# Optimization experiments

Hardware: AMD Instinct MI355X
Metric: run time of the kernel (lower is better)

## Reference

```python
import jax, jax.numpy as jnp
from jax import lax

D_MODEL = 2048
BATCH = 1
SEQ = 16384
DEPTH = 1

HEAD_DIM = 128
ROPE_THETA = 10000.0
Q_BLOCK = 128
LN_EPS = 1e-5
DEEPNORM_ALPHA = (2 * DEPTH) ** 0.25
DEEPNORM_BETA = (8 * DEPTH) ** -0.25
FFN_HIDDEN = 256 * ((8 * D_MODEL // 3 + 255) // 256)

NSA_HEADS = 8
NSA_KV_GROUPS = 2
NSA_HPG = NSA_HEADS // NSA_KV_GROUPS
CMP_BLOCK = 32
CMP_STRIDE = 16
CMP_HIDDEN = 2 * HEAD_DIM
SEL_BLOCK = 64
SEL_TOPK = 16
WIN = 512

DIL_PATTERNS = ((128, 1), (512, 4), (2048, 16))
N_DIL = len(DIL_PATTERNS)
DIL_HPG = 4
DIL_HEADS = N_DIL * DIL_HPG

NSA_Q_W = NSA_HEADS * HEAD_DIM
NSA_KV_W = NSA_KV_GROUPS * HEAD_DIM
NSA_GATE_W = NSA_HEADS * 3
DIL_W = DIL_HEADS * HEAD_DIM
IN_SIZES = (NSA_Q_W, NSA_KV_W, NSA_KV_W, NSA_KV_W, NSA_KV_W, NSA_KV_W, NSA_KV_W, NSA_GATE_W,
            DIL_W, DIL_W, DIL_W, D_MODEL, D_MODEL)
IN_WIDTH = sum(IN_SIZES)
BRANCH_A_W = NSA_HEADS * HEAD_DIM
BRANCH_B_W = DIL_HPG * HEAD_DIM


def _layer_norm(x, g, b):
    xf = x.astype(jnp.float32)
    mu = jnp.mean(xf, -1, keepdims=True)
    var = jnp.mean(jnp.square(xf - mu), -1, keepdims=True)
    y = (xf - mu) * lax.rsqrt(var + LN_EPS) * g.astype(jnp.float32) + b.astype(jnp.float32)
    return y.astype(x.dtype)


def _swiglu(x, w_gate, w_up, w_down):
    return (jax.nn.silu(x @ w_gate) * (x @ w_up)) @ w_down


def _rope(x):
    s = x.shape[-2]
    inv = ROPE_THETA ** (-jnp.arange(0, HEAD_DIM, 2, dtype=jnp.float32) / HEAD_DIM)
    ang = jnp.arange(s, dtype=jnp.float32)[:, None] * inv[None, :]
    cos, sin = jnp.cos(ang), jnp.sin(ang)
    x1, x2 = jnp.split(x.astype(jnp.float32), 2, axis=-1)
    return jnp.concatenate([x1 * cos - x2 * sin, x2 * cos + x1 * sin], -1).astype(x.dtype)


def _masked_softmax(s, mask):
    s = jnp.where(mask, s, -jnp.inf)
    m = jnp.max(s, -1, keepdims=True)
    m = jnp.where(jnp.isfinite(m), m, 0.0)
    e = jnp.exp(s - m)
    d = jnp.sum(e, -1, keepdims=True)
    return e / jnp.where(d > 0, d, 1.0)


def _compress(t, pos, w1, w2):
    s = t.shape[2]
    n_cmp = (s - CMP_BLOCK) // CMP_STRIDE + 1
    idx = jnp.arange(n_cmp)[:, None] * CMP_STRIDE + jnp.arange(CMP_BLOCK)[None, :]
    blk = t[:, :, idx] + pos.astype(t.dtype)
    blk = blk.reshape(blk.shape[:3] + (CMP_BLOCK * HEAD_DIM,))
    return jax.nn.gelu(blk @ w1) @ w2


def _nsa(q, k_cmp, v_cmp, k_slc, v_slc, k_win, v_win, gate_logits,
         ck_pos, ck_w1, ck_w2, cv_pos, cv_w1, cv_w2):
    b, _, s, _ = q.shape
    G, HPG, dh = NSA_KV_GROUPS, NSA_HPG, HEAD_DIM
    scale = dh ** -0.5
    q_plain = q.reshape(b, G, HPG, s, dh)
    q_rot = _rope(q).reshape(b, G, HPG, s, dh)
    kc = _compress(k_cmp, ck_pos, ck_w1, ck_w2)
    vc = _compress(v_cmp, cv_pos, cv_w1, cv_w2)
    n_cmp = kc.shape[2]
    n_sel = s // SEL_BLOCK
    top = min(SEL_TOPK, n_sel)
    cmp_end = jnp.arange(n_cmp) * CMP_STRIDE + CMP_BLOCK - 1
    c0 = jnp.arange(n_cmp) * CMP_STRIDE
    s0 = jnp.arange(n_sel) * SEL_BLOCK
    overlap = jnp.clip(jnp.minimum(c0[:, None] + CMP_BLOCK, s0[None, :] + SEL_BLOCK)
                       - jnp.maximum(c0[:, None], s0[None, :]), 0)
    cmp_to_sel = overlap.astype(jnp.float32) / CMP_STRIDE
    ks = _rope(k_slc).reshape(b, G, n_sel, SEL_BLOCK, dh)
    vs = v_slc.reshape(b, G, n_sel, SEL_BLOCK, dh)
    pad = ((0, 0), (0, 0), (WIN, 0), (0, 0))
    kw = jnp.pad(_rope(k_win), pad)
    vw = jnp.pad(v_win, pad)
    gates = jax.nn.sigmoid(gate_logits.astype(jnp.float32)).reshape(b, s, G, HPG, 3).transpose(0, 2, 3, 1, 4)
    bi = jnp.arange(b)[:, None, None, None]
    gi = jnp.arange(G)[None, :, None, None]
    blk_id = jnp.arange(n_sel)

    def block(i):
        start = i * Q_BLOCK
        t = start + jnp.arange(Q_BLOCK)
        qc = lax.dynamic_slice_in_dim(q_plain, start, Q_BLOCK, axis=3)
        qr = lax.dynamic_slice_in_dim(q_rot, start, Q_BLOCK, axis=3)
        sc = jnp.einsum('bghqd,bgnd->bghqn', qc, kc).astype(jnp.float32) * scale
        pc = _masked_softmax(sc, cmp_end[None, :] <= t[:, None])
        o_cmp = jnp.einsum('bghqn,bgnd->bghqd', pc.astype(vc.dtype), vc)
        imp = jnp.einsum('bghqn,nj->bgqj', pc, cmp_to_sel)
        cur = t // SEL_BLOCK
        valid = blk_id[None, :] <= cur[:, None]
        forced = (blk_id[None, :] == 0) | (blk_id[None, :] == cur[:, None]) | (blk_id[None, :] == cur[:, None] - 1)
        imp = jnp.where(valid, jnp.where(forced, jnp.inf, imp), -jnp.inf)
        _, top_idx = lax.top_k(imp, top)
        k_sel = ks[bi, gi, top_idx].reshape(b, G, Q_BLOCK, top * SEL_BLOCK, dh)
        v_sel = vs[bi, gi, top_idx].reshape(b, G, Q_BLOCK, top * SEL_BLOCK, dh)
        kpos = (top_idx[..., None] * SEL_BLOCK + jnp.arange(SEL_BLOCK)).reshape(b, G, Q_BLOCK, top * SEL_BLOCK)
        sel_mask = kpos <= t[:, None]
        ssl = jnp.einsum('bghqd,bgqkd->bghqk', qr, k_sel).astype(jnp.float32) * scale
        ps = _masked_softmax(ssl, sel_mask[:, :, None])
        o_slc = jnp.einsum('bghqk,bgqkd->bghqd', ps.astype(v_sel.dtype), v_sel)
        kwb = lax.dynamic_slice_in_dim(kw, start, Q_BLOCK + WIN, axis=2)
        vwb = lax.dynamic_slice_in_dim(vw, start, Q_BLOCK + WIN, axis=2)
        wpos = start - WIN + jnp.arange(Q_BLOCK + WIN)
        wmask = (wpos[None, :] >= 0) & (wpos[None, :] <= t[:, None]) & (wpos[None, :] > t[:, None] - WIN)
        sw = jnp.einsum('bghqd,bgkd->bghqk', qr, kwb).astype(jnp.float32) * scale
        pw = _masked_softmax(sw, wmask)
        o_win = jnp.einsum('bghqk,bgkd->bghqd', pw.astype(vwb.dtype), vwb)
        g = lax.dynamic_slice_in_dim(gates, start, Q_BLOCK, axis=3)
        o = g[..., 0:1] * o_cmp + g[..., 1:2] * o_slc + g[..., 2:3] * o_win
        return o.astype(q.dtype)

    out = lax.map(block, jnp.arange(s // Q_BLOCK))
    return out.transpose(1, 0, 4, 2, 3, 5).reshape(b, s, NSA_HEADS * dh)


def _dilated(q, k, v):
    b, _, s, dh = q.shape
    scale = dh ** -0.5
    qg = q.reshape(b, N_DIL, DIL_HPG, s, dh)
    kg = k.reshape(b, N_DIL, DIL_HPG, s, dh)
    vg = v.reshape(b, N_DIL, DIL_HPG, s, dh)

    def block(i):
        start = i * Q_BLOCK
        t = start + jnp.arange(Q_BLOCK)
        qb = lax.dynamic_slice_in_dim(qg, start, Q_BLOCK, axis=3)
        outs, lses = [], []
        for gidx, (win, dil) in enumerate(DIL_PATTERNS):
            n_keys = win // dil + 1
            kpos = t[:, None] - dil * jnp.arange(n_keys)[None, :]
            idx = jnp.maximum(kpos, 0)
            kk = kg[:, gidx][:, :, idx]
            vv = vg[:, gidx][:, :, idx]
            sc = jnp.einsum('bhqd,bhqkd->bhqk', qb[:, gidx], kk).astype(jnp.float32) * scale
            sc = jnp.where(kpos >= 0, sc, -jnp.inf)
            lse = jax.nn.logsumexp(sc, axis=-1)
            p = jnp.exp(sc - lse[..., None])
            outs.append(jnp.einsum('bhqk,bhqkd->bhqd', p.astype(vv.dtype), vv).astype(jnp.float32))
            lses.append(lse)
        w = jax.nn.softmax(jnp.stack(lses), axis=0)
        o = jnp.sum(w[..., None] * jnp.stack(outs), axis=0)
        return o.astype(q.dtype)

    out = lax.map(block, jnp.arange(s // Q_BLOCK))
    return out.transpose(1, 0, 3, 2, 4).reshape(b, s, DIL_HPG * dh)


def _mixer(h, w_in, ck_pos, ck_w1, ck_w2, cv_pos, cv_w1, cv_w2, w_branch_a, w_branch_b, w_o):
    b, s, _ = h.shape
    proj = h @ w_in
    points, acc = [], 0
    for size in IN_SIZES[:-1]:
        acc += size
        points.append(acc)
    (q_a, kc, vc, ksl, vsl, kwn, vwn, g_nsa, q_b, k_b, v_b, g_a, g_b) = jnp.split(proj, points, axis=-1)

    def heads(t, n):
        return t.reshape(b, s, n, HEAD_DIM).transpose(0, 2, 1, 3)

    y_a = _nsa(heads(q_a, NSA_HEADS), heads(kc, NSA_KV_GROUPS), heads(vc, NSA_KV_GROUPS),
               heads(ksl, NSA_KV_GROUPS), heads(vsl, NSA_KV_GROUPS), heads(kwn, NSA_KV_GROUPS),
               heads(vwn, NSA_KV_GROUPS), g_nsa, ck_pos, ck_w1, ck_w2, cv_pos, cv_w1, cv_w2) @ w_branch_a
    y_b = _dilated(_rope(heads(q_b, DIL_HEADS)), _rope(heads(k_b, DIL_HEADS)), heads(v_b, DIL_HEADS)) @ w_branch_b
    merged = jax.nn.sigmoid(g_a) * y_a + jax.nn.sigmoid(g_b) * y_b
    return merged @ w_o


def setup_inputs(seed: int = 0) -> dict:
    key = jax.random.key(seed)
    ks = jax.random.split(key, 26)
    L = DEPTH

    def nrm(k, shape, scale):
        return jax.random.normal(k, shape, jnp.float32) * scale

    def gain(k):
        return 1.0 + nrm(k, (L, D_MODEL), 0.02)

    return {
        "x": nrm(ks[0], (BATCH, SEQ, D_MODEL), 1.0),
        "ffn1_w_gate": nrm(ks[1], (L, D_MODEL, FFN_HIDDEN), D_MODEL ** -0.5),
        "ffn1_w_up": nrm(ks[2], (L, D_MODEL, FFN_HIDDEN), D_MODEL ** -0.5),
        "ffn1_w_down": nrm(ks[3], (L, FFN_HIDDEN, D_MODEL), DEEPNORM_BETA * FFN_HIDDEN ** -0.5),
        "ln_ffn1_g": gain(ks[4]),
        "ln_ffn1_b": nrm(ks[5], (L, D_MODEL), 0.02),
        "w_in": nrm(ks[6], (L, D_MODEL, IN_WIDTH), D_MODEL ** -0.5),
        "cmp_k_pos": nrm(ks[7], (L, CMP_BLOCK, HEAD_DIM), 0.1),
        "cmp_k_w1": nrm(ks[8], (L, CMP_BLOCK * HEAD_DIM, CMP_HIDDEN), (CMP_BLOCK * HEAD_DIM) ** -0.5),
        "cmp_k_w2": nrm(ks[9], (L, CMP_HIDDEN, HEAD_DIM), CMP_HIDDEN ** -0.5),
        "cmp_v_pos": nrm(ks[10], (L, CMP_BLOCK, HEAD_DIM), 0.1),
        "cmp_v_w1": nrm(ks[11], (L, CMP_BLOCK * HEAD_DIM, CMP_HIDDEN), (CMP_BLOCK * HEAD_DIM) ** -0.5),
        "cmp_v_w2": nrm(ks[12], (L, CMP_HIDDEN, HEAD_DIM), CMP_HIDDEN ** -0.5),
        "w_branch_a": nrm(ks[13], (L, BRANCH_A_W, D_MODEL), BRANCH_A_W ** -0.5),
        "w_branch_b": nrm(ks[14], (L, BRANCH_B_W, D_MODEL), BRANCH_B_W ** -0.5),
        "w_o": nrm(ks[15], (L, D_MODEL, D_MODEL), DEEPNORM_BETA * D_MODEL ** -0.5),
        "ln_mix_g": gain(ks[16]),
        "ln_mix_b": nrm(ks[17], (L, D_MODEL), 0.02),
        "ffn2_w_gate": nrm(ks[18], (L, D_MODEL, FFN_HIDDEN), D_MODEL ** -0.5),
        "ffn2_w_up": nrm(ks[19], (L, D_MODEL, FFN_HIDDEN), D_MODEL ** -0.5),
        "ffn2_w_down": nrm(ks[20], (L, FFN_HIDDEN, D_MODEL), DEEPNORM_BETA * FFN_HIDDEN ** -0.5),
        "ln_ffn2_g": gain(ks[21]),
        "ln_ffn2_b": nrm(ks[22], (L, D_MODEL), 0.02),
    }
# ... rest of the reference not shown
```

## Files before the change

kernel.hip:

```cpp
#include <hip/hip_runtime.h>
#include <hip/hip_cooperative_groups.h>
#include <cstdio>
#include <cstdint>
#include <cmath>
namespace cg = cooperative_groups;

#define LAS __attribute__((address_space(3)))
typedef unsigned short bf16_t;
typedef short bf16x8 __attribute__((ext_vector_type(8)));
typedef short s16x4 __attribute__((ext_vector_type(4)));
typedef float f32x4 __attribute__((ext_vector_type(4)));
typedef float f32x2 __attribute__((ext_vector_type(2)));
typedef unsigned u32x4 __attribute__((ext_vector_type(4)));
typedef unsigned u32x2 __attribute__((ext_vector_type(2)));

constexpr int S = 16384, DM = 2048, FF = 5632, NGU = 2 * FF, NWIN = 11520, WIN_SRC = 11288, PLD = 3072, NOLD = 1536;
constexpr float ALPHA = 1.189207115002721f;
constexpr float LN_EPS = 1e-5f;
constexpr float SL2 = 0.08838834764831845f * 1.4426950408889634f;
constexpr int PC_QA = 0, PC_KC = 1024, PC_VC = 1280, PC_QB = 1536;
constexpr size_t MiB = 1u << 20;
constexpr size_t WS_WAB = 1 * MiB, WS_WO = 13 * MiB, WS_CW1K = 21 * MiB, WS_CW1V = 23 * MiB, WS_CW2K = 25 * MiB, WS_CW2V = 25 * MiB + 65536, WS_CBIAS = 25 * MiB + 131072;
constexpr size_t WS_KC = 26 * MiB, WS_VC = 26 * MiB + 524288, WS_GN = 27 * MiB, WS_ST1 = 28 * MiB, WS_ST2 = 28 * MiB + 131072;
constexpr size_t WS_HF = 32 * MiB, WS_HB = 160 * MiB, WS_BIG = 224 * MiB;
constexpr size_t WS_GU = WS_BIG, WS_DN = WS_BIG + 44 * MiB, WS_ACT = WS_BIG + 66 * MiB;
constexpr size_t WS_KBF = WS_BIG + 96 * MiB, WS_VBF = WS_BIG + 144 * MiB;
constexpr size_t WS_PROJ = WS_BIG, WS_KSLF = WS_BIG + 192 * MiB, WS_VSLF = WS_BIG + 200 * MiB, WS_KWNF = WS_BIG + 208 * MiB, WS_VWNF = WS_BIG + 216 * MiB, WS_ROPE = WS_BIG + 224 * MiB;
constexpr size_t WS_WIN = 466 * MiB, WS_NSAOUT = 466 * MiB, WS_END = 514 * MiB;

constexpr int VROW = 288, VBUF_BYTES = 32 * VROW;
constexpr int IMP_LD = 260;
constexpr int OUT_OFF = VBUF_BYTES + 4 * IMP_LD * 4 + 256 + 512;
constexpr int WAVE_LDS = OUT_OFF + 4096;
constexpr int LDS_BYTES = 147456;
static_assert(8 * WAVE_LDS + 32 <= LDS_BYTES && 131072 <= LDS_BYTES, "LDS map");

typedef __bf16 bf16x2_t __attribute__((ext_vector_type(2)));
__device__ __forceinline__ unsigned cvt_pk_bf16(float lo, float hi) { f32x2 v = {lo, hi}; bf16x2_t b = __builtin_convertvector(v, bf16x2_t); return __builtin_bit_cast(unsigned, b); }
// ... 24 lines not shown
__host__ __device__ __forceinline__ int perm32(int rho) { const int n = rho >> 4, i = rho & 15; return 8 * (i >> 2) + 4 * n + (i & 3); }
struct Unit { int pm, pn; };
struct Gemm { const bf16_t* A; const bf16_t* Bt; int M, N, K, lda, ldb; };
struct StaticOrder {
    int nM, nN, nwg, G, c;
    __device__ void init(int M, int N, int G_, int c_) { nM = M / BM; nN = N / BM; nwg = nM * nN; G = G_; c = c_; }
    __device__ bool next(int i, Unit& u) const {
        const long L = (long)i * G + c; if (L >= nwg) return false;
        int wgid = (int)L; { const int q = nwg / NXCD, r = nwg % NXCD, xcd = wgid % NXCD, off = wgid / NXCD; wgid = (xcd < r ? xcd * (q + 1) : r * (q + 1) + (xcd - r) * q) + off; }
        const int nig = WGM * nN, gid = wgid / nig, fm = gid * WGM, gsz = (nM - fm) < WGM ? (nM - fm) : WGM;
        u.pm = fm + ((wgid % nig) % gsz); u.pn = (wgid % nig) / gsz; return true;
    }
};
typedef f32x4 Acc[2][2][4][2];

template <class Epi>
__device__ __forceinline__ void gemm_phase(LAS unsigned char* lds, const Gemm g, const StaticOrder& S_, const Epi& E, const int tid) {
    const int wid = __builtin_amdgcn_readfirstlane(tid >> 6), lane = tid & 63, wr = wid >> 2, wc = wid & 3, fr = lane & 15, fq = lane >> 4;
    const int K = g.K, nt = K / BK;
    unsigned voffA[2], voffB[2];
#pragma unroll
    for (int i = 0; i < 2; ++i) { int R, C; stage_rc(tid * 16 + i * 8192, R, C); const int Rb = Epi::PERM ? ((R & ~31) + perm32(R & 31)) : R;
        voffA[i] = (unsigned)(R * g.lda + C) * 2u; voffB[i] = (unsigned)(Rb * g.ldb + C) * 2u; }
    const size_t kstep = (size_t)(BK * 2);
    const size_t hstepA = (size_t)HALF * g.lda * 2, hstepB = (size_t)HALF * g.ldb * 2;
    const size_t tstepA = 2 * hstepA, tstepB = 2 * hstepB;
    const unsigned ldsw = (unsigned)wid * 1024u;
    const int aoff = lds_byte(wr * 64 + fr, fq * 8), boff = lds_byte(wc * 32 + fr, fq * 8);
#define PG8_SA(b, h) (((b) * 2 + (h)) * HTB)
#define PG8_SB(b, h) ((4 + (b) * 2 + (h)) * HTB)
#define PG8_STAGE(bufoff, gbase, voff) do { _Pragma("unroll") for (int _i = 0; _i < 2; ++_i) \
        __builtin_amdgcn_global_load_lds((const unsigned*)((const char*)(gbase) + (voff)[_i]), (LAS unsigned*)(lds + (bufoff) + ldsw + _i * 8192), 16, 0, 0); } while (0)
#define PG8_LDA(dst, b, h) do { _Pragma("unroll") for (int m = 0; m < 4; ++m) _Pragma("unroll") for (int k = 0; k < 2; ++k) dst[m][k] = *(const LAS bf16x8*)(lds + PG8_SA(b, h) + aoff + m * 2048 + k * 1024); } while (0)
#define PG8_LDB(dst, b, h) do { _Pragma("unroll") for (int n = 0; n < 2; ++n) _Pragma("unroll") for (int k = 0; k < 2; ++k) dst[n][k] = *(const LAS bf16x8*)(lds + PG8_SB(b, h) + boff + n * 2048 + k * 1024); } while (0)
#define PG8_MMA(ai, bj, At, Bt) do { __builtin_amdgcn_s_setprio(1); _Pragma("unroll") for (int m = 0; m < 4; ++m) _Pragma("unroll") for (int n = 0; n < 2; ++n) _Pragma("unroll") for (int k = 0; k < 2; ++k) \
        acc[ai][bj][m][n] = __builtin_amdgcn_mfma_f32_16x16x32_bf16(Bt[n][k], At[m][k], acc[ai][bj][m][n], 0, 0, 0); __builtin_amdgcn_s_setprio(0); } while (0)
#define PG8_WAIT_V(n) asm volatile("s_waitcnt vmcnt(" #n ")" ::: "memory")
#define PG8_WAIT_L(n) asm volatile("s_waitcnt lgkmcnt(" #n ")" ::: "memory")
#define PG8_BAR __builtin_amdgcn_s_barrier()
#define PG8_SCHED __builtin_amdgcn_sched_barrier(0)
    Unit cur, nxt; int ui = 0;
    if (!S_.next(0, cur)) return;
    Acc acc;
#pragma unroll
    for (int a = 0; a < 2; ++a)
#pragma unroll
        for (int b = 0; b < 2; ++b)
#pragma unroll
            for (int m = 0; m < 4; ++m)
#pragma unroll
                for (int n = 0; n < 2; ++n) acc[a][b][m][n] = (f32x4){0.f, 0.f, 0.f, 0.f};
// ... 95 lines not shown
#pragma unroll
            for (int m = 0; m < 4; ++m) {
                const int row = row0 + ai * 128 + m * 16; const size_t off = (size_t)row * DM + col0;
                const f32x2 st = *(const f32x2*)(stats + 2 * (size_t)row);
#pragma unroll
                for (int bj = 0; bj < 2; ++bj)
#pragma unroll
                    for (int n = 0; n < 2; ++n) { const int co = bj * 128 + n * 16;
                        const f32x4 r = *(const f32x4*)(pre + off + co), gv = *(const f32x4*)(g + col0 + co), bv = *(const f32x4*)(beta + col0 + co);
                        const f32x4 h = (r - st.x) * st.y * gv + bv;
                        *(f32x4*)(out + off + co) = h * a + acc[ai][bj][m][n] * b; }
                if (m & 1) asm volatile("" ::: "memory");
            }
    }
};
struct EpiWin {
    static constexpr bool PERM = true;
    bf16_t* proj; bf16_t* sigg; bf16_t* gn; const float* cs; bf16_t* kslf; bf16_t* kbf;
    __device__ __forceinline__ void operator()(const pg8::Acc& acc, const pg8::Unit& u, int wr, int wc, int fr, int fq) const {
        const int tile = u.pn, row0 = u.pm * 256 + wr * 64 + fr, cw = wc * 32 + 8 * fq;
        if (tile < 28) {
            const bool rope = (tile == 6) | (tile == 8) | (tile >= 10 && tile < 22);
            const int dcol = (tile < 6 ? tile : tile - 4) * 256;
            if (!rope) {
                if (tile == 7 || tile == 9) {
                    unsigned char* VF = (unsigned char*)kslf + (tile == 7 ? (size_t)8 << 20 : (size_t)24 << 20);
#pragma unroll
                    for (int ai = 0; ai < 2; ++ai)
#pragma unroll
                        for (int m = 0; m < 4; ++m) {
                            const int row = row0 + ai * 128 + m * 16, kp = row & 31;
                            const size_t rbase = (size_t)(row >> 5) * 4096 + (size_t)(((kp >> 2) & 3) * 16) * 8 + 4 * (kp >> 4) + (kp & 3);
#pragma unroll
                            for (int bj = 0; bj < 2; ++bj) {
                                const u32x2 w = pack8_fp8(acc[ai][bj][m][0], acc[ai][bj][m][1]);
                                unsigned char* vb = VF + (size_t)bj * 512 * 4096 + rbase + (size_t)(cw >> 4) * 512 + (size_t)(cw & 15) * 8;
                                vb[0] = (unsigned char)(w.x & 0xffu); vb[8] = (unsigned char)((w.x >> 8) & 0xffu); vb[16] = (unsigned char)((w.x >> 16) & 0xffu); vb[24] = (unsigned char)(w.x >> 24);
                                vb[32] = (unsigned char)(w.y & 0xffu); vb[40] = (unsigned char)((w.y >> 8) & 0xffu); vb[48] = (unsigned char)((w.y >> 16) & 0xffu); vb[56] = (unsigned char)(w.y >> 24);
                            }
                        }
                } else if (tile >= 22) {
                    unsigned char* VB = (unsigned char*)kbf + ((size_t)48 << 20);
#pragma unroll
                    for (int ai = 0; ai < 2; ++ai)
#pragma unroll
                        for (int m = 0; m < 4; ++m) {
                            const int row = row0 + ai * 128 + m * 16;
#pragma unroll
                            for (int bj = 0; bj < 2; ++bj) {
                                const int hd = 2 * (tile - 22) + bj, sh = 2 * (hd >> 2), tp = ((row & ((1 << sh) - 1)) << (14 - sh)) + (row >> sh), kp = tp & 31;
                                const u32x2 w = pack8_fp8(acc[ai][bj][m][0], acc[ai][bj][m][1]);
                                unsigned char* vb = VB + (((size_t)hd * 512 + (tp >> 5)) * 8 + (cw >> 4)) * 512 + (size_t)(((kp >> 2) & 3) * 16 + (cw & 15)) * 8 + 4 * (kp >> 4) + (kp & 3);
                                vb[0] = (unsigned char)(w.x & 0xffu); vb[8] = (unsigned char)((w.x >> 8) & 0xffu); vb[16] = (unsigned char)((w.x >> 16) & 0xffu); vb[24] = (unsigned char)(w.x >> 24);
                                vb[32] = (unsigned char)(w.y & 0xffu); vb[40] = (unsigned char)((w.y >> 8) & 0xffu); vb[48] = (unsigned char)((w.y >> 16) & 0xffu); vb[56] = (unsigned char)(w.y >> 24);
                            }
                        }
                } else {
// ... 98 lines not shown
    const int c = lane & 31;
    float v[32];
#pragma unroll
    for (int i = 0; i < 32; ++i) { const int kk = 2 * i + (lane >> 5); v[i] = (c < nvalid) ? W[(size_t)(k0 + kk) * ldw + scol0 + c] : 0.f; }
#pragma unroll
    for (int i = 0; i < 32; ++i) { const int kk = 2 * i + (lane >> 5); scr[kk * 33 + c] = v[i]; }
    asm volatile("s_waitcnt lgkmcnt(0)" ::: "memory");
    const int c8 = lane & 7;
#pragma unroll
    for (int j = 0; j < 4; ++j) { const int n = (lane >> 3) + 8 * j; const LAS float* s = scr + (8 * c8) * 33 + n;
        u32x4 o; o.x = cvt_pk_bf16(s[0 * 33], s[1 * 33]); o.y = cvt_pk_bf16(s[2 * 33], s[3 * 33]); o.z = cvt_pk_bf16(s[4 * 33], s[5 * 33]); o.w = cvt_pk_bf16(s[6 * 33], s[7 * 33]);
        if (FRAG) { const int c = drow0 + n, k = dk0 + 8 * c8; *(u32x4*)(WT + ((size_t)((c >> 4) * (ldt >> 5) + (k >> 5)) * 64 + ((k >> 3) & 3) * 16 + (c & 15)) * 8) = o; }
        else *(u32x4*)(WT + (size_t)(drow0 + n) * ldt + dk0 + 8 * c8) = o; }
    asm volatile("s_waitcnt lgkmcnt(0)" ::: "memory");
}
struct TrP { const float* W; int ldw, k0, scol0, nvalid; bf16_t* WT; int ldt, drow0, dk0; };
__device__ __forceinline__ void tr_load(float (&v)[32], const TrP& q, int lane) {
    const int c = lane & 31;
#pragma unroll
    for (int i = 0; i < 32; ++i) { const int kk = 2 * i + (lane >> 5); v[i] = (c < q.nvalid) ? q.W[(size_t)(q.k0 + kk) * q.ldw + q.scol0 + c] : 0.f; }
}
__device__ __forceinline__ void tr_store(const float (&v)[32], const TrP& q, LAS float* scr, int lane) {
    const int c = lane & 31;
#pragma unroll
    for (int i = 0; i < 32; ++i) { const int kk = 2 * i + (lane >> 5); scr[kk * 33 + c] = v[i]; }
    asm volatile("s_waitcnt lgkmcnt(0)" ::: "memory");
    const int c8 = lane & 7;
#pragma unroll
    for (int j = 0; j < 4; ++j) { const int n = (lane >> 3) + 8 * j; const LAS float* s = scr + (8 * c8) * 33 + n;
        u32x4 o; o.x = cvt_pk_bf16(s[0 * 33], s[1 * 33]); o.y = cvt_pk_bf16(s[2 * 33], s[3 * 33]); o.z = cvt_pk_bf16(s[4 * 33], s[5 * 33]); o.w = cvt_pk_bf16(s[6 * 33], s[7 * 33]);
        *(u32x4*)(q.WT + (size_t)(q.drow0 + n) * q.ldt + q.dk0 + 8 * c8) = o; }
    asm volatile("s_waitcnt lgkmcnt(0)" ::: "memory");
}
template <class F>
__device__ __forceinline__ void tr_stream(int n, int gw, int ngw, const F& params, LAS float* scr, int lane) {
    int it = gw; if (it >= n) return;
    float va[32], vb[32];
    TrP pa = params(it), pb = pa; tr_load(va, pa, lane);
    for (;;) {
        const int it2 = it + ngw; const bool has2 = it2 < n;
        if (has2) { pb = params(it2); tr_load(vb, pb, lane); }
        tr_store(va, pa, scr, lane);
        if (!has2) break;
        const int it3 = it2 + ngw; const bool has3 = it3 < n;
        if (has3) { pa = params(it3); tr_load(va, pa, lane); }
        tr_store(vb, pb, scr, lane);
// ... 1 lines not shown
        it = it3;
    }
}
__device__ __forceinline__ int win_src_col(int r) {
    if (r >= WIN_SRC) return -1;
    if (r >= 11264) return 2560 + (r - 11264);
    const int tile = r >> 8; int j = r & 255;
    const bool rope = (tile == 6) | (tile == 8) | (tile >= 10 && tile < 22);
    if (rope) { const int q = j >> 6, d = j & 63; j = (q & 1) * 128 + (q >> 1) * 64 + d; }
    const int c = tile * 256 + j;
    return c < 2560 ? c : c + 24;
}
__device__ __forceinline__ void conv_ffn(const float* Wg, const float* Wu, const float* Wd, bf16_t* GU, bf16_t* DN, LAS float* scr, int gw, int ngw, int lane) {
    constexpr int I_G = 32 * 176;
    tr_stream(2 * I_G, gw, ngw, [&](int it) { const int which = it / I_G, r = it % I_G, kb = r / 176, nb = r % 176, c0 = nb * 32;
        return TrP{which ? Wu : Wg, FF, kb * 64, c0, 32, GU, DM, 256 * (c0 >> 7) + (c0 & 127) + which * 128, kb * 64}; }, scr, lane);
    tr_stream(88 * 64, gw, ngw, [&](int it) { const int kb = it / 64, nb = it % 64; return TrP{Wd, DM, kb * 64, nb * 32, 32, DN, FF, nb * 32, kb * 64}; }, scr, lane);
}
__device__ __forceinline__ void ln_rows(const float* in, float* outf, bf16_t* outb, const float* g, const float* b, int gw, int ngw, int lane, float* stats = nullptr) {
    f32x4 gv[8], bv[8];
#pragma unroll
    for (int j = 0; j < 8; ++j) { gv[j] = *(const f32x4*)(g + 4 * (lane + 64 * j)); bv[j] = *(const f32x4*)(b + 4 * (lane + 64 * j)); }
    for (int row = gw; row < S; row += ngw) {
        const float* xr = in + (size_t)row * DM; f32x4 v[8]; float s = 0.f;
#pragma unroll
        for (int j = 0; j < 8; ++j) { v[j] = *(const f32x4*)(xr + 4 * (lane + 64 * j)); s += (v[j][0] + v[j][1]) + (v[j][2] + v[j][3]); }
        const float mean = wave_sum(s) * (1.f / DM); float s2 = 0.f;
#pragma unroll
        for (int j = 0; j < 8; ++j) { v[j] = v[j] - mean; s2 += (v[j][0] * v[j][0] + v[j][1] * v[j][1]) + (v[j][2] * v[j][2] + v[j][3] * v[j][3]); }
        const float rstd = 1.f / sqrtf(wave_sum(s2) * (1.f / DM) + LN_EPS);
        if (stats && lane == 0) *(f32x2*)(stats + 2 * (size_t)row) = (f32x2){mean, rstd};
#pragma unroll
        for (int j = 0; j < 8; ++j) { const f32x4 o = v[j] * rstd * gv[j] + bv[j];
            if (outf) *(f32x4*)(outf + (size_t)row * DM + 4 * (lane + 64 * j)) = o;
            if (outb) { u32x2 w; w.x = cvt_pk_bf16(o[0], o[1]); w.y = cvt_pk_bf16(o[2], o[3]); *(u32x2*)(outb + (size_t)row * DM + 4 * (lane + 64 * j)) = w; } }
    }
}

struct AState { float m, l; f32x4 o[8]; };
__device__ __forceinline__ void astate_init(AState& s) { s.m = -1e30f; s.l = 0.f;
#pragma unroll
    for (int i = 0; i < 8; ++i) s.o[i] = (f32x4){0.f, 0.f, 0.f, 0.f}; }
__device__ __forceinline__ int clampi(int v, int lo, int hi) { return v < lo ? lo : (v > hi ? hi : v); }

__device__ __forceinline__ void load_k(bf16x8 (&kf)[2][4], const bf16_t* __restrict__ Kb, int ld, int pos0, int dpos, int posmax, int l16, int kq) {
#pragma unroll
    for (int T = 0; T < 2; ++T) { const int p = clampi(pos0 + dpos * (16 * T + l16), 0, posmax); const bf16_t* kp = Kb + (size_t)p * ld + 8 * kq;
#pragma unroll
        for (int s = 0; s < 4; ++s) kf[T][s] = *(const bf16x8*)(kp + 32 * s); }
}
// ... 256 lines not shown
        const int d3 = desc(i + 3 < n ? i + 3 : n - 1);
        F8_STEP(fb, fa, d1, d3);
        if (i + 2 >= n) break;
        const int d4 = desc(i + 4 < n ? i + 4 : n - 1);
        F8_STEP(fc, fb, d2, d4);
        d0 = d3; d1 = d4;
    }
#undef F8_STEP
}
__device__ __forceinline__ float quad_total(float v) { v += __shfl_xor(v, 16); v += __shfl_xor(v, 32); return v; }

__device__ __forceinline__ void dilated_unit(int unit, const bf16_t* proj, const bf16_t* kbf, bf16_t* nsaout, int lane) {
    const int l16 = lane & 15, kq = lane >> 4;
    const int hg = (unit >> 4) & 3, r16 = unit & 15, ut = unit >> 6;
    const int t0 = r16 + 256 * ut, tc = t0 + 16 * l16;
    const unsigned char* kb8 = (const unsigned char*)kbf; const unsigned char* vb8 = kb8 + ((size_t)48 << 20);
    AState st; astate_init(st);
#pragma unroll 1
    for (int pt = 0; pt < 3; ++pt) {
        const int sh = 2 * pt, head = 4 * pt + hg;
        const bf16_t* qrow = proj + (size_t)tc * PLD + PC_QB + head * 128 + 8 * kq;
        i64_t q8[4];
#pragma unroll
        for (int s = 0; s < 4; ++s) { const bf16x8 qv = *(const bf16x8*)(qrow + 32 * s); f32x4 a, b;
#pragma unroll
            for (int j = 0; j < 4; ++j) { a[j] = bf2f((unsigned short)qv[j]) * SL2; b[j] = bf2f((unsigned short)qv[4 + j]) * SL2; }
            q8[s] = __builtin_bit_cast(i64_t, pack8_fp8(a, b)); }
        const int base = (r16 & ((1 << sh) - 1)) << (14 - sh), u0 = t0 >> sh, ui = u0 + (16 >> sh) * l16;
        const int lo = base + (ui - 128 < 0 ? 0 : ui - 128), hi = base + ui;
        const int first = (base + (u0 - 128 < 0 ? 0 : u0 - 128)) >> 5, last = (base + u0 + 15 * (16 >> sh)) >> 5;
        unsigned long long hoff = (unsigned long long)head * S * 128; asm volatile("" : "+s"(hoff));
// ... 200 lines not shown
            const unsigned tg = og / nx;
            if (og + 1u == (tg + 1u) * nx) xb_add(&bar[XB_TOPGEN], 1u);
            else XB_SPIN(xb_ld(&bar[XB_TOPGEN]) == tg, bar);
            __builtin_amdgcn_fence(__ATOMIC_ACQUIRE, "agent");
            xb_add(&bar[XB_XGEN(b.x)], 1u);
            asm volatile("s_waitcnt vmcnt(0)" ::: "memory");
        } else {
            XB_SPIN(xb_ld(&bar[XB_XGEN(b.x)]) == gen, bar);
            __builtin_amdgcn_fence(__ATOMIC_ACQUIRE, "agent");
            asm volatile("s_waitcnt vmcnt(0)" ::: "memory");
        }
    }
    __syncthreads();
}

struct Params { const float* in[23]; float* out; unsigned char* ws; float inv_freq[64]; };

__global__ void __launch_bounds__(512, 2) fwd_megakernel(Params P) {
    extern __shared__ __attribute__((aligned(16))) unsigned char lds_raw[];
    LAS unsigned char* lds = (LAS unsigned char*)lds_raw;
    cg::grid_group grid = cg::this_grid();
    const int wave_s = __builtin_amdgcn_readfirstlane(threadIdx.x >> 6);
#define PHASE_WS unsigned long long wsv_ = (unsigned long long)P.ws; asm volatile("" : "+s"(wsv_)); unsigned char* ws = (unsigned char*)(__attribute__((address_space(1))) unsigned char*)wsv_; unsigned z_ = 0u; asm volatile("" : "+v"(z_)); const int tid = wave_s * 64 + (int)__builtin_amdgcn_mbcnt_hi(~0u, __builtin_amdgcn_mbcnt_lo(~0u, z_)); \
    const int lane = tid & 63, wave = __builtin_amdgcn_readfirstlane(tid >> 6), G = gridDim.x, gw = blockIdx.x * 8 + wave, ngw = G * 8; \
    const size_t gtid = (size_t)blockIdx.x * 512 + tid, gthreads = (size_t)G * 512; \
    LAS unsigned char* wl = lds + wave * WAVE_LDS; LAS float* scr = (LAS float*)wl; (void)lane; (void)gw; (void)ngw; (void)gtid; (void)gthreads; (void)wl; (void)scr
#define WAB ((bf16_t*)(ws + WS_WAB))
#define WO ((bf16_t*)(ws + WS_WO))
#define CW1K ((bf16_t*)(ws + WS_CW1K))
#define CW1V ((bf16_t*)(ws + WS_CW1V))
#define CW2K ((bf16_t*)(ws + WS_CW2K))
#define CW2V ((bf16_t*)(ws + WS_CW2V))
#define CBIAS ((float*)(ws + WS_CBIAS))
#define KC ((bf16_t*)(ws + WS_KC))
#define VC ((bf16_t*)(ws + WS_VC))
#define GN ((bf16_t*)(ws + WS_GN))
#define ST1 ((float*)(ws + WS_ST1))
#define ST2 ((float*)(ws + WS_ST2))
#define HF ((float*)(ws + WS_HF))
#define HB ((bf16_t*)(ws + WS_HB))
#define GU ((bf16_t*)(ws + WS_GU))
#define DN ((bf16_t*)(ws + WS_DN))
#define ACT ((bf16_t*)(ws + WS_ACT))
#define PROJ ((bf16_t*)(ws + WS_PROJ))
#define KSLF ((bf16_t*)(ws + WS_KSLF))
#define KBF ((bf16_t*)(ws + WS_KBF))
#define VBF ((bf16_t*)(ws + WS_VBF))
#define VSLF ((bf16_t*)(ws + WS_VSLF))
#define KWNF ((bf16_t*)(ws + WS_KWNF))
#define VWNF ((bf16_t*)(ws + WS_VWNF))
#define RCOS ((float*)(ws + WS_ROPE))
// ... 5 lines not shown
#define CG_SYNC() do { asm volatile("s_waitcnt vmcnt(0) lgkmcnt(0)" ::: "memory"); grid.sync(); \
        if (__builtin_amdgcn_readfirstlane(threadIdx.x >> 6) == 0) { __builtin_amdgcn_fence(__ATOMIC_ACQUIRE, "agent"); asm volatile("s_waitcnt vmcnt(0)" ::: "memory"); } \
        __syncthreads(); } while (0)
    volatile LAS unsigned* xst = (volatile LAS unsigned*)(lds + 8 * WAVE_LDS);
    if (threadIdx.x < 2) xst[threadIdx.x] = 0u;
    __syncthreads();
    const XcdBarrier xbar = xcd_barrier_post((unsigned*)P.ws, xst);
    __syncthreads();
    const int vbid = (int)(xst[2] * 8u + xbar.x);
#define GRID_SYNC() do { asm volatile("s_waitcnt vmcnt(0) lgkmcnt(0)" ::: "memory"); unsigned zz_ = 0u; asm volatile("" : "+v"(zz_)); \
        xcd_barrier(xbar, wave_s * 64 + (int)__builtin_amdgcn_mbcnt_hi(~0u, __builtin_amdgcn_mbcnt_lo(~0u, zz_))); } while (0)

    { PHASE_WS;
        conv_ffn(P.in[1], P.in[2], P.in[3], GU, DN, scr, gw, ngw, lane);
        { const float* win = P.in[6]; bf16_t* wint = WINT;
          tr_stream(32 * 360, gw, ngw, [&](int it) { const int kb = it / 360, nb = it % 360, dr = nb * 32; const int sc = win_src_col(dr);
              return TrP{win, WIN_SRC, kb * 64, sc < 0 ? 0 : sc, sc < 0 ? 0 : (dr == 11264 ? 24 : 32), wint, DM, dr, kb * 64}; }, scr, lane); }
        for (int it = gw; it < 16 * 64; it += ngw) { const int kb = it / 64, nb = it % 64; tr_item(P.in[13], DM, kb * 64, nb * 32, 32, WAB, 1024, nb * 32, kb * 64, scr, lane); }
        for (int it = gw; it < 8 * 64; it += ngw) { const int kb = it / 64, nb = it % 64; tr_item(P.in[14], DM, kb * 64, nb * 32, 32, WAB + (size_t)DM * 1024, 512, nb * 32, kb * 64, scr, lane); }
        for (int it = gw; it < 32 * 64; it += ngw) { const int kb = it / 64, nb = it % 64; tr_item(P.in[15], DM, kb * 64, nb * 32, 32, WO, DM, nb * 32, kb * 64, scr, lane); }
        for (int it = gw; it < 2 * 64 * 8; it += ngw) { const int w = it / 512, r = it % 512, kb = r / 8, nb = r % 8; tr_item<true>(w ? P.in[11] : P.in[8], 256, kb * 64, nb * 32, 32, w ? CW1V : CW1K, 4096, nb * 32, kb * 64, scr, lane); }
        for (int it = gw; it < 2 * 4 * 4; it += ngw) { const int w = it / 16, r = it % 16, kb = r / 4, nb = r % 4; tr_item(w ? P.in[12] : P.in[9], 128, kb * 64, nb * 32, 32, w ? CW2V : CW2K, 256, nb * 32, kb * 64, scr, lane); }
        { const float* x = P.in[0];
            for (size_t i = gtid; i < (size_t)S * DM / 8; i += gthreads) { const f32x4 a = *(const f32x4*)(x + 8 * i), b = *(const f32x4*)(x + 8 * i + 4); *(u32x4*)(HB + 8 * i) = pack8(a, b); } }
        for (int o = gw; o < 512; o += ngw) { const int w = o >> 8, c = o & 255; const float* pos = w ? P.in[10] : P.in[7]; const float* w1 = w ? P.in[11] : P.in[8];
            float s = 0.f; for (int kk = lane; kk < 4096; kk += 64) s += pos[kk] * w1[(size_t)kk * 256 + c];
            s = wave_sum(s); if (lane == 0) CBIAS[o] = s; }
    }
    CG_SYNC();
    { PHASE_WS; pg8::Gemm g{HB, GU, S, NGU, DM, DM, DM}; SO.init(S, NGU, G, (int)blockIdx.x); EpiSwiglu E{ACT}; pg8::gemm_phase(lds, g, SO, E, tid); }
    GRID_SYNC();
    { PHASE_WS; pg8::Gemm g{ACT, DN, S, DM, FF, FF, FF}; SO.init(S, DM, G, (int)blockIdx.x); EpiResF32 E{P.in[0], HF, ALPHA, 0.5f}; pg8::gemm_phase(lds, g, SO, E, tid); }
    GRID_SYNC();
    { PHASE_WS;
        ln_rows(HF, nullptr, HB, P.in[4], P.in[5], gw, ngw, lane, ST1);
        for (size_t i = gtid; i < (size_t)S * 64; i += gthreads) { const int t = (int)(i >> 6), j = (int)(i & 63); const float ang = (float)t * P.inv_freq[j]; RCOS[i] = cosf(ang); RSIN[i] = sinf(ang); }
    }
    GRID_SYNC();
    { PHASE_WS; pg8::Gemm g{HB, WINT, S, NWIN, DM, DM, DM}; SO.init(S, NWIN, G, (int)blockIdx.x); EpiWin E{PROJ, SIGG, GN, RCOS, KSLF, KBF}; pg8::gemm_phase(lds, g, SO, E, tid); }
    GRID_SYNC();
    { PHASE_WS;
      int vb = (int)blockIdx.x;
      { bool ok = true; unsigned* cen = (unsigned*)P.ws;
#pragma unroll
        for (int j = 0; j < 8; ++j) ok &= (xb_ld(&cen[XB_XCNT(j)]) * 8u == (unsigned)G);
        if (ok) vb = vbid; }
        for (int u = blockIdx.x; u < 256; u += G) { const int kv = u >> 7; compress_unit(u, PROJ, kv ? CW1V : CW1K, kv ? CW2V : CW2K, CBIAS + 256 * kv, kv ? VC : KC, lds, wave, lane); }
        if ((G & 7) == 0) {
            const int x = vb & 7, lw = (vb >> 3) * 8 + wave, nlw = (G >> 3) * 8;
            for (int j = lw; j < 512; j += nlw) dilated_unit(64 * (x + 8 * (j >> 6)) + (j & 63), PROJ, KBF, NSAOUT, lane);
        } else { for (int u = gw; u < 4096; u += ngw) dilated_unit(u, PROJ, KBF, NSAOUT, lane); }
    }
    GRID_SYNC();
    { PHASE_WS;
      int vb = (int)blockIdx.x;
      { bool ok = true; unsigned* cen = (unsigned*)P.ws;
#pragma unroll
        for (int j = 0; j < 8; ++j) ok &= (xb_ld(&cen[XB_XCNT(j)]) * 8u == (unsigned)G);
        if (ok) vb = vbid; }
      if ((G & 7) == 0) {
          const int bx = vb, x = bx & 7, g = x & 1, wj = ((bx >> 3) * 4 + (x >> 1)) * 8 + wave, nwj = (G >> 1) * 8;
// ... 42 lines not shown
```

Measured before the change: 4.065 ms.

## Split input projection: FP8 GEMM for sigmoid-gate columns, separate small gate GEMM

The fused input projection GEMM is split. The first 7168 output columns stay in bf16. The 4096 sigmoid-gate columns now run as an FP8 GEMM, using FP8-packed activations written by the LayerNorm pass and FP8-transposed weights, with a new epilogue that applies the sigmoid. The small NSA gate projection (24 columns) moves to a dedicated per-tile MFMA routine that runs in the next phase, and the K/V buffer offsets are halved to fit the new layout. This cuts memory traffic and MFMA time on the large gate projection, at the cost of FP8 precision in the gate values (no scaling is applied) and an extra LayerNorm output write.

```diff
diff --git a/kernel.hip b/kernel.hip
--- a/kernel.hip
+++ b/kernel.hip
@@ -21,7 +21,7 @@
 constexpr int PC_QA = 0, PC_KC = 1024, PC_VC = 1280, PC_QB = 1536;
 constexpr size_t MiB = 1u << 20;
 constexpr size_t WS_WAB = 1 * MiB, WS_WO = 13 * MiB, WS_CW1K = 21 * MiB, WS_CW1V = 23 * MiB, WS_CW2K = 25 * MiB, WS_CW2V = 25 * MiB + 65536, WS_CBIAS = 25 * MiB + 131072;
-constexpr size_t WS_KC = 26 * MiB, WS_VC = 26 * MiB + 524288, WS_GN = 27 * MiB, WS_ST1 = 28 * MiB, WS_ST2 = 28 * MiB + 131072;
+constexpr size_t WS_KC = 26 * MiB, WS_VC = 26 * MiB + 524288, WS_GN = 27 * MiB, WS_ST1 = 28 * MiB, WS_ST2 = 28 * MiB + 131072, WS_WGF = 29 * MiB;
 constexpr size_t WS_HF = 32 * MiB, WS_HB = 160 * MiB, WS_BIG = 224 * MiB;
 constexpr size_t WS_GU = WS_BIG, WS_DN = WS_BIG + 44 * MiB, WS_ACT = WS_BIG + 66 * MiB;
 constexpr size_t WS_KBF = WS_BIG + 96 * MiB, WS_VBF = WS_BIG + 144 * MiB;
@@ -76,7 +76,7 @@
 };
 typedef f32x4 Acc[2][2][4][2];
 
-template <class Epi>
+template <class Epi, bool FP8 = false>
 __device__ __forceinline__ void gemm_phase(LAS unsigned char* lds, const Gemm g, const StaticOrder& S_, const Epi& E, const int tid) {
     const int wid = __builtin_amdgcn_readfirstlane(tid >> 6), lane = tid & 63, wr = wid >> 2, wc = wid & 3, fr = lane & 15, fq = lane >> 4;
     const int K = g.K, nt = K / BK;
@@ -96,7 +96,9 @@
 #define PG8_LDA(dst, b, h) do { _Pragma("unroll") for (int m = 0; m < 4; ++m) _Pragma("unroll") for (int k = 0; k < 2; ++k) dst[m][k] = *(const LAS bf16x8*)(lds + PG8_SA(b, h) + aoff + m * 2048 + k * 1024); } while (0)
 #define PG8_LDB(dst, b, h) do { _Pragma("unroll") for (int n = 0; n < 2; ++n) _Pragma("unroll") for (int k = 0; k < 2; ++k) dst[n][k] = *(const LAS bf16x8*)(lds + PG8_SB(b, h) + boff + n * 2048 + k * 1024); } while (0)
 #define PG8_MMA(ai, bj, At, Bt) do { __builtin_amdgcn_s_setprio(1); _Pragma("unroll") for (int m = 0; m < 4; ++m) _Pragma("unroll") for (int n = 0; n < 2; ++n) _Pragma("unroll") for (int k = 0; k < 2; ++k) \
-        acc[ai][bj][m][n] = __builtin_amdgcn_mfma_f32_16x16x32_bf16(Bt[n][k], At[m][k], acc[ai][bj][m][n], 0, 0, 0); __builtin_amdgcn_s_setprio(0); } while (0)
+        { if (FP8) { typedef long i64v2 __attribute__((ext_vector_type(2))); const i64v2 b2 = __builtin_bit_cast(i64v2, Bt[n][k]), a2 = __builtin_bit_cast(i64v2, At[m][k]); \
+            acc[ai][bj][m][n] = __builtin_amdgcn_mfma_f32_16x16x32_fp8_fp8(b2[0], a2[0], acc[ai][bj][m][n], 0, 0, 0); acc[ai][bj][m][n] = __builtin_amdgcn_mfma_f32_16x16x32_fp8_fp8(b2[1], a2[1], acc[ai][bj][m][n], 0, 0, 0); } \
+          else acc[ai][bj][m][n] = __builtin_amdgcn_mfma_f32_16x16x32_bf16(Bt[n][k], At[m][k], acc[ai][bj][m][n], 0, 0, 0); } __builtin_amdgcn_s_setprio(0); } while (0)
 #define PG8_WAIT_V(n) asm volatile("s_waitcnt vmcnt(" #n ")" ::: "memory")
 #define PG8_WAIT_L(n) asm volatile("s_waitcnt lgkmcnt(" #n ")" ::: "memory")
 #define PG8_BAR __builtin_amdgcn_s_barrier()
@@ -222,11 +224,31 @@
             }
     }
 };
+struct EpiSig {
+    static constexpr bool PERM = true;
+    bf16_t* sigg;
+    __device__ __forceinline__ void operator()(const pg8::Acc& acc, const pg8::Unit& u, int wr, int wc, int fr, int fq) const {
+        const int row0 = u.pm * 256 + wr * 64 + fr, cw = wc * 32 + 8 * fq;
+#pragma unroll
+        for (int ai = 0; ai < 2; ++ai)
+#pragma unroll
+            for (int m = 0; m < 4; ++m)
+#pragma unroll
+                for (int bj = 0; bj < 2; ++bj) {
+                    f32x4 v[2];
+#pragma unroll
+                    for (int n = 0; n < 2; ++n)
+#pragma unroll
+                        for (int e = 0; e < 4; ++e) v[n][e] = fsigmoid(acc[ai][bj][m][n][e]);
+                    *(u32x4*)(sigg + (size_t)(row0 + ai * 128 + m * 16) * 4096 + u.pn * 256 + bj * 128 + cw) = pack8(v[0], v[1]);
+                }
+    }
+};
 struct EpiWin {
     static constexpr bool PERM = true;
-    bf16_t* proj; bf16_t* sigg; bf16_t* gn; const float* cs; bf16_t* kslf; bf16_t* kbf;
+    bf16_t* proj; bf16_t* sigg; bf16_t* gn; const float* cs; bf16_t* kslf; bf16_t* kbf; int tile_off;
     __device__ __forceinline__ void operator()(const pg8::Acc& acc, const pg8::Unit& u, int wr, int wc, int fr, int fq) const {
-        const int tile = u.pn, row0 = u.pm * 256 + wr * 64 + fr, cw = wc * 32 + 8 * fq;
+        const int tile = u.pn + tile_off, row0 = u.pm * 256 + wr * 64 + fr, cw = wc * 32 + 8 * fq;
         if (tile < 28) {
             const bool rope = (tile == 6) | (tile == 8) | (tile >= 10 && tile < 22);
             const int dcol = (tile < 6 ? tile : tile - 4) * 256;
@@ -248,7 +270,7 @@
                             }
                         }
                 } else if (tile >= 22) {
-                    unsigned char* VB = (unsigned char*)kbf + ((size_t)48 << 20);
+                    unsigned char* VB = (unsigned char*)kbf + ((size_t)24 << 20);
 #pragma unroll
                     for (int ai = 0; ai < 2; ++ai)
 #pragma unroll
@@ -377,7 +399,7 @@
         else *(u32x4*)(WT + (size_t)(drow0 + n) * ldt + dk0 + 8 * c8) = o; }
     asm volatile("s_waitcnt lgkmcnt(0)" ::: "memory");
 }
-struct TrP { const float* W; int ldw, k0, scol0, nvalid; bf16_t* WT; int ldt, drow0, dk0; };
+struct TrP { const float* W; int ldw, k0, scol0, nvalid; bf16_t* WT; int ldt, drow0, dk0; int fp8; };
 __device__ __forceinline__ void tr_load(float (&v)[32], const TrP& q, int lane) {
     const int c = lane & 31;
 #pragma unroll
@@ -391,8 +413,10 @@
     const int c8 = lane & 7;
 #pragma unroll
     for (int j = 0; j < 4; ++j) { const int n = (lane >> 3) + 8 * j; const LAS float* s = scr + (8 * c8) * 33 + n;
-        u32x4 o; o.x = cvt_pk_bf16(s[0 * 33], s[1 * 33]); o.y = cvt_pk_bf16(s[2 * 33], s[3 * 33]); o.z = cvt_pk_bf16(s[4 * 33], s[5 * 33]); o.w = cvt_pk_bf16(s[6 * 33], s[7 * 33]);
-        *(u32x4*)(q.WT + (size_t)(q.drow0 + n) * q.ldt + q.dk0 + 8 * c8) = o; }
+        if (q.fp8) { const f32x4 a = {s[0 * 33], s[1 * 33], s[2 * 33], s[3 * 33]}, b = {s[4 * 33], s[5 * 33], s[6 * 33], s[7 * 33]};
+            *(u32x2*)((unsigned char*)q.WT + (size_t)(q.drow0 + n) * q.ldt + q.dk0 + 8 * c8) = pack8_fp8(a, b); }
+        else { u32x4 o; o.x = cvt_pk_bf16(s[0 * 33], s[1 * 33]); o.y = cvt_pk_bf16(s[2 * 33], s[3 * 33]); o.z = cvt_pk_bf16(s[4 * 33], s[5 * 33]); o.w = cvt_pk_bf16(s[6 * 33], s[7 * 33]);
+            *(u32x4*)(q.WT + (size_t)(q.drow0 + n) * q.ldt + q.dk0 + 8 * c8) = o; } }
     asm volatile("s_waitcnt lgkmcnt(0)" ::: "memory");
 }
 template <class F>
@@ -424,10 +448,10 @@
 __device__ __forceinline__ void conv_ffn(const float* Wg, const float* Wu, const float* Wd, bf16_t* GU, bf16_t* DN, LAS float* scr, int gw, int ngw, int lane) {
     constexpr int I_G = 32 * 176;
     tr_stream(2 * I_G, gw, ngw, [&](int it) { const int which = it / I_G, r = it % I_G, kb = r / 176, nb = r % 176, c0 = nb * 32;
-        return TrP{which ? Wu : Wg, FF, kb * 64, c0, 32, GU, DM, 256 * (c0 >> 7) + (c0 & 127) + which * 128, kb * 64}; }, scr, lane);
-    tr_stream(88 * 64, gw, ngw, [&](int it) { const int kb = it / 64, nb = it % 64; return TrP{Wd, DM, kb * 64, nb * 32, 32, DN, FF, nb * 32, kb * 64}; }, scr, lane);
-}
-__device__ __forceinline__ void ln_rows(const float* in, float* outf, bf16_t* outb, const float* g, const float* b, int gw, int ngw, int lane, float* stats = nullptr) {
+        return TrP{which ? Wu : Wg, FF, kb * 64, c0, 32, GU, DM, 256 * (c0 >> 7) + (c0 & 127) + which * 128, kb * 64, 0}; }, scr, lane);
+    tr_stream(88 * 64, gw, ngw, [&](int it) { const int kb = it / 64, nb = it % 64; return TrP{Wd, DM, kb * 64, nb * 32, 32, DN, FF, nb * 32, kb * 64, 0}; }, scr, lane);
+}
+__device__ __forceinline__ void ln_rows(const float* in, float* outf, bf16_t* outb, const float* g, const float* b, int gw, int ngw, int lane, float* stats = nullptr, unsigned char* out8 = nullptr) {
     f32x4 gv[8], bv[8];
 #pragma unroll
     for (int j = 0; j < 8; ++j) { gv[j] = *(const f32x4*)(g + 4 * (lane + 64 * j)); bv[j] = *(const f32x4*)(b + 4 * (lane + 64 * j)); }
@@ -443,7 +467,8 @@
 #pragma unroll
         for (int j = 0; j < 8; ++j) { const f32x4 o = v[j] * rstd * gv[j] + bv[j];
             if (outf) *(f32x4*)(outf + (size_t)row * DM + 4 * (lane + 64 * j)) = o;
-            if (outb) { u32x2 w; w.x = cvt_pk_bf16(o[0], o[1]); w.y = cvt_pk_bf16(o[2], o[3]); *(u32x2*)(outb + (size_t)row * DM + 4 * (lane + 64 * j)) = w; } }
+            if (outb) { u32x2 w; w.x = cvt_pk_bf16(o[0], o[1]); w.y = cvt_pk_bf16(o[2], o[3]); *(u32x2*)(outb + (size_t)row * DM + 4 * (lane + 64 * j)) = w; }
+            if (out8) { unsigned w8 = 0u; w8 = __builtin_amdgcn_cvt_pk_fp8_f32(o[0], o[1], w8, false); w8 = __builtin_amdgcn_cvt_pk_fp8_f32(o[2], o[3], w8, true); *(unsigned*)(out8 + (size_t)row * DM + 4 * (lane + 64 * j)) = w8; } }
     }
 }
 
@@ -730,7 +755,7 @@
     const int l16 = lane & 15, kq = lane >> 4;
     const int hg = (unit >> 4) & 3, r16 = unit & 15, ut = unit >> 6;
     const int t0 = r16 + 256 * ut, tc = t0 + 16 * l16;
-    const unsigned char* kb8 = (const unsigned char*)kbf; const unsigned char* vb8 = kb8 + ((size_t)48 << 20);
+    const unsigned char* kb8 = (const unsigned char*)kbf; const unsigned char* vb8 = kb8 + ((size_t)24 << 20);
     AState st; astate_init(st);
 #pragma unroll 1
     for (int pt = 0; pt < 3; ++pt) {
@@ -961,6 +986,22 @@
     __syncthreads();
 }
 
+__device__ __forceinline__ void gate_tile(int tile, const bf16_t* __restrict__ hb, const bf16_t* __restrict__ wgf, bf16_t* __restrict__ gn, int lane) {
+    const int l16 = lane & 15, kq = lane >> 4;
+    const bf16_t* ap = hb + (size_t)(16 * tile + l16) * DM + 8 * kq; const bf16_t* bp = wgf + (size_t)lane * 8;
+    f32x4 acc[2] = {(f32x4){0.f, 0.f, 0.f, 0.f}, (f32x4){0.f, 0.f, 0.f, 0.f}};
+#pragma unroll 8
+    for (int s2 = 0; s2 < 64; ++s2) {
+        const bf16x8 af = *(const bf16x8*)(ap + 32 * s2);
+        const bf16x8 b0 = *(const bf16x8*)(bp + (size_t)s2 * 512), b1 = *(const bf16x8*)(bp + (size_t)(64 + s2) * 512);
+        acc[0] = __builtin_amdgcn_mfma_f32_16x16x32_bf16(af, b0, acc[0], 0, 0, 0); acc[1] = __builtin_amdgcn_mfma_f32_16x16x32_bf16(af, b1, acc[1], 0, 0, 0);
+    }
+#pragma unroll
+    for (int ct = 0; ct < 2; ++ct)
+#pragma unroll
+        for (int r = 0; r < 4; ++r) gn[(size_t)(16 * tile + 4 * kq + r) * 32 + 16 * ct + l16] = (bf16_t)(cvt_pk_bf16(fsigmoid(acc[ct][r]), 0.f) & 0xffffu);
+}
+
 struct Params { const float* in[23]; float* out; unsigned char* ws; float inv_freq[64]; };
 
 __global__ void __launch_bounds__(512, 2) fwd_megakernel(Params P) {
@@ -982,6 +1023,9 @@
 #define KC ((bf16_t*)(ws + WS_KC))
 #define VC ((bf16_t*)(ws + WS_VC))
 #define GN ((bf16_t*)(ws + WS_GN))
+#define WGF ((bf16_t*)(ws + WS_WGF))
+#define W8 ((unsigned char*)(ws + WS_WIN) + (size_t)7168 * DM * 2)
+#define H8 ((unsigned char*)(ws + WS_BIG) + ((size_t)144 << 20))
 #define ST1 ((float*)(ws + WS_ST1))
 #define ST2 ((float*)(ws + WS_ST2))
 #define HF ((float*)(ws + WS_HF))
@@ -1017,8 +1061,10 @@
     { PHASE_WS;
         conv_ffn(P.in[1], P.in[2], P.in[3], GU, DN, scr, gw, ngw, lane);
         { const float* win = P.in[6]; bf16_t* wint = WINT;
-          tr_stream(32 * 360, gw, ngw, [&](int it) { const int kb = it / 360, nb = it % 360, dr = nb * 32; const int sc = win_src_col(dr);
-              return TrP{win, WIN_SRC, kb * 64, sc < 0 ? 0 : sc, sc < 0 ? 0 : (dr == 11264 ? 24 : 32), wint, DM, dr, kb * 64}; }, scr, lane); }
+          tr_stream(32 * 352, gw, ngw, [&](int it) { const int kb = it / 352, nb = it % 352, dr = nb * 32; const int sc = win_src_col(dr);
+              if (dr < 7168) return TrP{win, WIN_SRC, kb * 64, sc, 32, wint, DM, dr, kb * 64, 0};
+              return TrP{win, WIN_SRC, kb * 64, sc, 32, (bf16_t*)W8, DM, dr - 7168, kb * 64, 1}; }, scr, lane);
+          for (int it = gw; it < 32; it += ngw) tr_item<true>(win, WIN_SRC, it * 64, 2560, 24, WGF, DM, 0, it * 64, scr, lane); }
         for (int it = gw; it < 16 * 64; it += ngw) { const int kb = it / 64, nb = it % 64; tr_item(P.in[13], DM, kb * 64, nb * 32, 32, WAB, 1024, nb * 32, kb * 64, scr, lane); }
         for (int it = gw; it < 8 * 64; it += ngw) { const int kb = it / 64, nb = it % 64; tr_item(P.in[14], DM, kb * 64, nb * 32, 32, WAB + (size_t)DM * 1024, 512, nb * 32, kb * 64, scr, lane); }
         for (int it = gw; it < 32 * 64; it += ngw) { const int kb = it / 64, nb = it % 64; tr_item(P.in[15], DM, kb * 64, nb * 32, 32, WO, DM, nb * 32, kb * 64, scr, lane); }
@@ -1036,11 +1082,13 @@
     { PHASE_WS; pg8::Gemm g{ACT, DN, S, DM, FF, FF, FF}; SO.init(S, DM, G, (int)blockIdx.x); EpiResF32 E{P.in[0], HF, ALPHA, 0.5f}; pg8::gemm_phase(lds, g, SO, E, tid); }
     GRID_SYNC();
     { PHASE_WS;
-        ln_rows(HF, nullptr, HB, P.in[4], P.in[5], gw, ngw, lane, ST1);
+        ln_rows(HF, nullptr, HB, P.in[4], P.in[5], gw, ngw, lane, ST1, H8);
         for (size_t i = gtid; i < (size_t)S * 64; i += gthreads) { const int t = (int)(i >> 6), j = (int)(i & 63); const float ang = (float)t * P.inv_freq[j]; RCOS[i] = cosf(ang); RSIN[i] = sinf(ang); }
     }
     GRID_SYNC();
-    { PHASE_WS; pg8::Gemm g{HB, WINT, S, NWIN, DM, DM, DM}; SO.init(S, NWIN, G, (int)blockIdx.x); EpiWin E{PROJ, SIGG, GN, RCOS, KSLF, KBF}; pg8::gemm_phase(lds, g, SO, E, tid); }
+    { PHASE_WS; pg8::Gemm g{HB, WINT, S, 7168, DM, DM, DM}; SO.init(S, 7168, G, (int)blockIdx.x); EpiWin E{PROJ, SIGG, GN, RCOS, KSLF, KBF, 0}; pg8::gemm_phase(lds, g, SO, E, tid); }
+    { PHASE_WS; pg8::Gemm g{(const bf16_t*)H8, (const bf16_t*)W8, S, 4096, DM / 2, DM / 2, DM / 2}; SO.init(S, 4096, G, (int)blockIdx.x); EpiSig E{SIGG};
+      pg8::gemm_phase<EpiSig, true>(lds, g, SO, E, tid); }
     GRID_SYNC();
     { PHASE_WS;
       int vb = (int)blockIdx.x;
@@ -1048,6 +1096,7 @@
 #pragma unroll
         for (int j = 0; j < 8; ++j) ok &= (xb_ld(&cen[XB_XCNT(j)]) * 8u == (unsigned)G);
         if (ok) vb = vbid; }
+        for (int t = gw; t < S / 16; t += ngw) gate_tile(t, HB, WGF, GN, lane);
         for (int u = blockIdx.x; u < 256; u += G) { const int kv = u >> 7; compress_unit(u, PROJ, kv ? CW1V : CW1K, kv ? CW2V : CW2K, CBIAS + 256 * kv, kv ? VC : KC, lds, wave, lane); }
         if ((G & 7) == 0) {
             const int x = vb & 7, lw = (vb >> 3) * 8 + wave, nlw = (G >> 3) * 8;
```

Result: no change. 4.039 ms, median of 2 (-0.6%).
